# Optimization experiments

Hardware: AMD Instinct MI355X
Metric: run time of the kernel (lower is better)

Reference implementation:

```python
import jax, jax.numpy as jnp
from jax import lax

D_MODEL = 1024
BATCH = 16
SEQ = 256
DEPTH = 2
DEC_BATCH = 2
DEC_SEQ = 4096
PAST_LEN = 512

GRID_W = 64
HEAD_DIM = 64
N_HEADS_A = 16
N_KV_A = 4
WINDOW = 128
BLOCK = 128
N_HEADS_B = 16
WIN_R = 8
WIN_C = 16
D_FF = 2816
CONV_W = 3
ROPE_BASE = 10000.0
EPS = 1e-6
SCALE = HEAD_DIM ** -0.5
N_A = (DEPTH + 1) // 2
N_B = DEPTH // 2


def rmsnorm(x, w):
    xf = x.astype(jnp.float32)
    y = xf * lax.rsqrt(jnp.mean(xf * xf, axis=-1, keepdims=True) + EPS)
    return (y * w.astype(jnp.float32)).astype(x.dtype)


def adaln(cond, w_ada, b_ada):
    m = jax.nn.silu(cond) @ w_ada + b_ada
    return [t[:, None, :] for t in jnp.split(m, 6, axis=-1)]


def modulate(h, shift, scale):
    return h * (1 + scale) + shift


def project_qkv(h, w_qkv, qn, kn, n_heads, n_kv):
    b, l, _ = h.shape
    qkv = h @ w_qkv
    q, k, v = jnp.split(qkv, [n_heads * HEAD_DIM, (n_heads + n_kv) * HEAD_DIM], axis=-1)
    q = rmsnorm(q.reshape(b, l, n_heads, HEAD_DIM), qn)
    k = rmsnorm(k.reshape(b, l, n_kv, HEAD_DIM), kn)
    v = v.reshape(b, l, n_kv, HEAD_DIM)
    return q, k, v


def rope_1d(x, pos):
    half = x.shape[-1] // 2
    freqs = ROPE_BASE ** (-jnp.arange(half, dtype=jnp.float32) / half)
    ang = pos.astype(jnp.float32)[:, None] * freqs[None, :]
    cos = jnp.cos(ang)[:, None, :]
    sin = jnp.sin(ang)[:, None, :]
    xf = x.astype(jnp.float32)
    x1, x2 = xf[..., :half], xf[..., half:]
    return jnp.concatenate([x1 * cos - x2 * sin, x2 * cos + x1 * sin], axis=-1).astype(x.dtype)


def rope_2d(x):
    t = jnp.arange(x.shape[1])
    half = HEAD_DIM // 2
    return jnp.concatenate([rope_1d(x[..., :half], t // GRID_W), rope_1d(x[..., half:], t % GRID_W)], axis=-1)


def context_attention(q, k, v, sink):
    b, lc, h, _ = q.shape
    n_kv = k.shape[2]
    g = h // n_kv
    qg = q.reshape(b, lc, n_kv, g, HEAD_DIM)
    s = jnp.einsum('bqkgd,bckd->bkgqc', qg, k).astype(jnp.float32) * SCALE
    if sink is not None:
        sk = jnp.broadcast_to(sink.astype(jnp.float32).reshape(n_kv, g)[None, :, :, None, None], s.shape[:-1] + (1,))
        s = jnp.concatenate([s, sk], axis=-1)
    p = jax.nn.softmax(s, axis=-1)[..., :lc].astype(v.dtype)
    o = jnp.einsum('bkgqc,bckd->bqkgd', p, v)
    return o.reshape(b, lc, h * HEAD_DIM)


def window_attention_latent(q, k, v, kc, vc, sink):
    b, l, h, _ = q.shape
    n_kv = k.shape[2]
    g = h // n_kv
    lc = kc.shape[1]
    nb = l // BLOCK
    qb = q.reshape(b, nb, BLOCK, n_kv, g, HEAD_DIM)
    pad = ((0, 0), (BLOCK, BLOCK), (0, 0), (0, 0))
    kp = jnp.pad(k, pad).reshape(b, nb + 2, BLOCK, n_kv, HEAD_DIM)
    vp = jnp.pad(v, pad).reshape(b, nb + 2, BLOCK, n_kv, HEAD_DIM)
    kb = jnp.concatenate([kp[:, :-2], kp[:, 1:-1], kp[:, 2:]], axis=2)
    vb = jnp.concatenate([vp[:, :-2], vp[:, 1:-1], vp[:, 2:]], axis=2)
    qpos = jnp.arange(nb)[:, None] * BLOCK + jnp.arange(BLOCK)[None, :]
    kpos = jnp.arange(nb)[:, None] * BLOCK - BLOCK + jnp.arange(3 * BLOCK)[None, :]
    valid = (jnp.abs(qpos[:, :, None] - kpos[:, None, :]) <= WINDOW) & (kpos[:, None, :] >= 0) & (kpos[:, None, :] < l)
    s_loc = jnp.einsum('bnqkgd,bnjkd->bkgnqj', qb, kb).astype(jnp.float32) * SCALE
    s_loc = jnp.where(valid[None, None, None], s_loc, -jnp.inf)
    s_ctx = jnp.einsum('bnqkgd,bckd->bkgnqc', qb, kc).astype(jnp.float32) * SCALE
    s_sink = jnp.broadcast_to(sink.astype(jnp.float32).reshape(n_kv, g)[None, :, :, None, None, None], s_loc.shape[:-1] + (1,))
    p = jax.nn.softmax(jnp.concatenate([s_loc, s_ctx, s_sink], axis=-1), axis=-1)
    p_loc = p[..., :3 * BLOCK].astype(v.dtype)
    p_ctx = p[..., 3 * BLOCK:3 * BLOCK + lc].astype(v.dtype)
    o = jnp.einsum('bkgnqj,bnjkd->bnqkgd', p_loc, vb) + jnp.einsum('bkgnqc,bckd->bnqkgd', p_ctx, vc)
    return o.reshape(b, l, h * HEAD_DIM)


def neighborhood_attention_latent(q, k, v, kc, vc, rpb):
    b, l, h, _ = q.shape
    rows = l // GRID_W
    wr = min(WIN_R, rows)
    r = jnp.arange(rows)
    rs = jnp.clip(r - wr // 2, 0, rows - wr)
    key_rows = rs[:, None] + jnp.arange(wr)[None, :]
    qg = q.reshape(b, rows, GRID_W, h, HEAD_DIM)
    kg = k.reshape(b, rows, GRID_W, h, HEAD_DIM)[:, key_rows]
    vg = v.reshape(b, rows, GRID_W, h, HEAD_DIM)[:, key_rows]
    col = jnp.arange(GRID_W)
    cs = jnp.clip(col - WIN_C // 2, 0, GRID_W - WIN_C)
    col_ok = (col[None, :] >= cs[:, None]) & (col[None, :] < cs[:, None] + WIN_C)
    dr = key_rows - r[:, None]
    dc = jnp.clip(col[None, :] - col[:, None], -(WIN_C - 1), WIN_C - 1)
    bias = rpb.astype(jnp.float32)[:, dr[:, None, :, None] + WIN_R - 1, dc[None, :, None, :] + WIN_C - 1]
    s_loc = jnp.einsum('brqhd,brikhd->bhrqik', qg, kg).astype(jnp.float32) * SCALE + bias[None]
    s_loc = jnp.where(col_ok[None, None, None, :, None, :], s_loc, -jnp.inf)
    s_loc = s_loc.reshape(b, h, rows, GRID_W, wr * GRID_W)
    s_ctx = jnp.einsum('brqhd,bchd->bhrqc', qg, kc).astype(jnp.float32) * SCALE
    p = jax.nn.softmax(jnp.concatenate([s_loc, s_ctx], axis=-1), axis=-1)
    p_loc = p[..., :wr * GRID_W].astype(v.dtype)
    p_ctx = p[..., wr * GRID_W:].astype(v.dtype)
    o = jnp.einsum('bhrqj,brjhd->brqhd', p_loc, vg.reshape(b, rows, wr * GRID_W, h, HEAD_DIM))
    o = o + jnp.einsum('bhrqc,bchd->brqhd', p_ctx, vc)
    return o.reshape(b, l, h * HEAD_DIM)


def conv_ffn(h, w_up, conv_w, conv_b, w_down):
    l = h.shape[1]
    u = h @ w_up
    half = CONV_W // 2
    up = jnp.pad(u, ((0, 0), (half, half), (0, 0)))
    u = sum(up[:, o:o + l] * conv_w[o] for o in range(CONV_W)) + conv_b
    gate, val = jnp.split(u, 2, axis=-1)
    return (jax.nn.silu(gate) * val) @ w_down


def setup_inputs(seed: int = 0) -> dict:
    key = jax.random.key(seed)
    ks = jax.random.split(key, 26)
    f32 = jnp.float32

    def nrm(k, shape, scale):
        return jax.random.normal(k, shape, f32) * scale

    qkv_a = (N_HEADS_A + 2 * N_KV_A) * HEAD_DIM
    qkv_b = 3 * N_HEADS_B * HEAD_DIM
    return {
        'x_prompt': nrm(ks[0], (BATCH, SEQ, D_MODEL), 1.0),
        'x_sample': nrm(ks[1], (DEC_BATCH, DEC_SEQ, D_MODEL), 1.0),
        'cache_k_a': nrm(ks[2], (DEC_BATCH, N_A, PAST_LEN, N_KV_A, HEAD_DIM), 1.0),
        'cache_v_a': nrm(ks[3], (DEC_BATCH, N_A, PAST_LEN, N_KV_A, HEAD_DIM), 1.0),
        'cache_k_b': nrm(ks[4], (DEC_BATCH, N_B, PAST_LEN, N_HEADS_B, HEAD_DIM), 1.0),
        'cache_v_b': nrm(ks[5], (DEC_BATCH, N_B, PAST_LEN, N_HEADS_B, HEAD_DIM), 1.0),
        'c': nrm(ks[6], (DEC_BATCH, D_MODEL), 1.0),
        'c_ctx': nrm(ks[7], (D_MODEL,), 1.0),
        'norm_attn_w': 1.0 + nrm(ks[8], (DEPTH, D_MODEL), 0.05),
        'norm_ffn_w': 1.0 + nrm(ks[9], (DEPTH, D_MODEL), 0.05),
        'w_ada': nrm(ks[10], (DEPTH, D_MODEL, 6 * D_MODEL), D_MODEL ** -0.5),
        'b_ada': nrm(ks[11], (DEPTH, 6 * D_MODEL), 0.02),
        'w_qkv_a': nrm(ks[12], (N_A, D_MODEL, qkv_a), D_MODEL ** -0.5),
        'q_norm_a': 1.0 + nrm(ks[13], (N_A, HEAD_DIM), 0.05),
        'k_norm_a': 1.0 + nrm(ks[14], (N_A, HEAD_DIM), 0.05),
        'sink_a': nrm(ks[15], (N_A, N_HEADS_A), 0.5),
        'w_o_a': nrm(ks[16], (N_A, N_HEADS_A * HEAD_DIM, D_MODEL), (N_HEADS_A * HEAD_DIM) ** -0.5),
        'w_qkv_b': nrm(ks[17], (N_B, D_MODEL, qkv_b), D_MODEL ** -0.5),
        'q_norm_b': 1.0 + nrm(ks[18], (N_B, HEAD_DIM), 0.05),
        'k_norm_b': 1.0 + nrm(ks[19], (N_B, HEAD_DIM), 0.05),
        'rpb_b': nrm(ks[20], (N_B, N_HEADS_B, 2 * WIN_R - 1, 2 * WIN_C - 1), 0.5),
        'w_o_b': nrm(ks[21], (N_B, N_HEADS_B * HEAD_DIM, D_MODEL), (N_HEADS_B * HEAD_DIM) ** -0.5),
        'w_up': nrm(ks[22], (DEPTH, D_MODEL, 2 * D_FF), D_MODEL ** -0.5),
        'conv_w': nrm(ks[23], (DEPTH, CONV_W, 2 * D_FF), 0.5),
        'conv_b': nrm(ks[24], (DEPTH, 2 * D_FF), 0.02),
        'w_down': nrm(ks[25], (DEPTH, D_FF, D_MODEL), D_FF ** -0.5),
    }


def reference(x_prompt, x_sample, cache_k_a, cache_v_a, cache_k_b, cache_v_b, c, c_ctx,
              norm_attn_w, norm_ffn_w, w_ada, b_ada,
              w_qkv_a, q_norm_a, k_norm_a, sink_a, w_o_a,
              w_qkv_b, q_norm_b, k_norm_b, rpb_b, w_o_b,
              w_up, conv_w, conv_b, w_down):
    xp = x_prompt
    xs = x_sample
    new_k_a, new_v_a, new_k_b, new_v_b = [], [], [], []
    for i in range(DEPTH):
        j = i // 2
        mp = adaln(c_ctx[None, :], w_ada[i], b_ada[i])
        ms = adaln(c, w_ada[i], b_ada[i])
        hp = modulate(rmsnorm(xp, norm_attn_w[i]), mp[0], mp[1])
        hs = modulate(rmsnorm(xs, norm_attn_w[i]), ms[0], ms[1])
        if i % 2 == 0:
            q, k, v = project_qkv(hp, w_qkv_a[j], q_norm_a[j], k_norm_a[j], N_HEADS_A, N_KV_A)
            op = context_attention(q, k, v, sink_a[j]) @ w_o_a[j]
            new_k_a.append(k)
            new_v_a.append(v)
            q, k, v = project_qkv(hs, w_qkv_a[j], q_norm_a[j], k_norm_a[j], N_HEADS_A, N_KV_A)
            o_s = window_attention_latent(rope_2d(q), rope_2d(k), v, cache_k_a[:, j], cache_v_a[:, j], sink_a[j]) @ w_o_a[j]
        else:
            q, k, v = project_qkv(hp, w_qkv_b[j], q_norm_b[j], k_norm_b[j], N_HEADS_B, N_HEADS_B)
            op = context_attention(q, k, v, None) @ w_o_b[j]
            new_k_b.append(k)
            new_v_b.append(v)
            q, k, v = project_qkv(hs, w_qkv_b[j], q_norm_b[j], k_norm_b[j], N_HEADS_B, N_HEADS_B)
            o_s = neighborhood_attention_latent(q, k, v, cache_k_b[:, j], cache_v_b[:, j], rpb_b[j]) @ w_o_b[j]
        xp = xp + mp[2] * op
        xs = xs + ms[2] * o_s
        hp = modulate(rmsnorm(xp, norm_ffn_w[i]), mp[3], mp[4])
        hs = modulate(rmsnorm(xs, norm_ffn_w[i]), ms[3], ms[4])
        xp = xp + mp[5] * conv_ffn(hp, w_up[i], conv_w[i], conv_b[i], w_down[i])
        xs = xs + ms[5] * conv_ffn(hs, w_up[i], conv_w[i], conv_b[i], w_down[i])
    return (xp, xs, jnp.stack(new_k_a, axis=1), jnp.stack(new_v_a, axis=1), jnp.stack(new_k_b, axis=1), jnp.stack(new_v_b, axis=1))
```

## Files before the change

kernel.hip:

```cpp
#include <hip/hip_runtime.h>
#include <hip/hip_cooperative_groups.h>
#include <cstdio>
#include <cstdint>
namespace cg = cooperative_groups;
namespace pg8 {
#define PG8_LAS __attribute__((address_space(3)))
typedef unsigned short bf16_t;
typedef short bf16x8 __attribute__((ext_vector_type(8)));
typedef float f32x4 __attribute__((ext_vector_type(4)));
typedef unsigned u32x4 __attribute__((ext_vector_type(4)));
constexpr int BM = 256, BK = 64, HALF = 128, HTB = HALF * BK * 2  , STAGE_BYTES = 8 * HTB, NXCD = 8, WGM = 8;

__host__ __device__ __forceinline__ int lds_byte(int r, int c) { const int st = (r >> 4) * 2 + (c >> 5), rr = r & 15, cc = c & 31, ob = rr * 64 + cc * 2; return st * 1024 + (ob ^ (((ob >> 9) & 1) << 5)); }
__host__ __device__ __forceinline__ void stage_rc(int b, int& R, int& C) { const int st = b / 1024, sb = b % 1024, swz = sb ^ (((sb >> 9) & 1) << 5); R = (st >> 1) * 16 + swz / 64; C = (st & 1) * 32 + (swz % 64) / 2; }
__host__ __device__ __forceinline__ int perm32(int rho) { const int n = rho >> 4, i = rho & 15; return 8 * (i >> 2) + 4 * n + (i & 3); }

struct Unit { int pm, pn; };
struct Gemm { const bf16_t* A; const bf16_t* Bt; int M, N, K; };

struct StaticOrder {
    int nM, nN, nwg, G, c;
    __host__ __device__ void init(int M, int N, int G_, int c_) { nM = M / BM; nN = N / BM; nwg = nM * nN; G = G_; c = c_; }
    __host__ __device__ bool next(int i, Unit& u) const {
        const long L = (long)i * G + c; if (L >= nwg) return false;
// ... 315 lines not shown
            for (int bj = 0; bj < 2; ++bj)
#pragma unroll
                for (int n = 0; n < 2; ++n) { const int col = bj * 128 + 32 * wc + 16 * n + 4 * fq;
                    if (fr == 0) *(LAS f32x4*)(xch + (g * 2 + 0) * 256 + col) = (ai == 0 && zr0) ? z4 : acc[ai][bj][0][n];
                    if (fr == 15) *(LAS f32x4*)(xch + (g * 2 + 1) * 256 + col) = (ai == 1 && zr255) ? z4 : acc[ai][bj][3][n]; } }
        asm volatile("s_waitcnt lgkmcnt(0)" ::: "memory"); __builtin_amdgcn_s_barrier(); asm volatile("" ::: "memory");
        const int fbase = u.pn * 128 + 32 * wc + 4 * fq;
#pragma unroll
        for (int n = 0; n < 2; ++n) {
            const int f0 = fbase + 16 * n;
            f32x4 wg[3], wv[3];
#pragma unroll
            for (int o = 0; o < 3; ++o) { wg[o] = *(const f32x4*)(cw + o * DUP + f0); wv[o] = *(const f32x4*)(cw + o * DUP + DFF + f0); }
            const f32x4 bg = *(const f32x4*)(cb + f0), bv = *(const f32x4*)(cb + DFF + f0);
#pragma unroll
            for (int ai = 0; ai < 2; ++ai) {
                const int g = ai * 2 + wr;
                f32x4 bp[2], bn[2];
#pragma unroll
                for (int bj = 0; bj < 2; ++bj) { const int col = bj * 128 + 32 * wc + 16 * n + 4 * fq;
                    bp[bj] = g > 0 ? *(const LAS f32x4*)(xch + ((g - 1) * 2 + 1) * 256 + col) : z4;
                    bn[bj] = g < 3 ? *(const LAS f32x4*)(xch + ((g + 1) * 2 + 0) * 256 + col) : z4; }
#pragma unroll
                for (int m = 0; m < 4; ++m) {
                    f32x4 cv[2];
#pragma unroll
                    for (int bj = 0; bj < 2; ++bj) {
                        f32x4 cur = acc[ai][bj][m][n];
                        if (ai == 0 && m == 0) cur = zr0 ? z4 : cur;
                        if (ai == 1 && m == 3) cur = zr255 ? z4 : cur;
                        f32x4 ps = m > 0 ? acc[ai][bj][m - 1][n] : bp[bj];
                        f32x4 ns = m < 3 ? acc[ai][bj][m + 1][n] : bn[bj];
                        f32x4 tp, tn, pv, nv;
#pragma unroll
                        for (int i = 0; i < 4; ++i) { tp[i] = fr == 15 ? ps[i] : cur[i]; tn[i] = fr == 0 ? ns[i] : cur[i]; }
#pragma unroll
                        for (int i = 0; i < 4; ++i) { pv[i] = __shfl(tp[i], src_prev); nv[i] = __shfl(tn[i], src_next); }
                        const f32x4 w0 = bj ? wv[0] : wg[0], w1 = bj ? wv[1] : wg[1], w2 = bj ? wv[2] : wg[2], bb = bj ? bv : bg;
                        cv[bj] = w0 * pv + w1 * cur + w2 * nv + bb;
                    }
                    f32x4 r;
#pragma unroll
                    for (int i = 0; i < 4; ++i) r[i] = silu_f(cv[0][i]) * cv[1][i];
                    const int R = ai * 128 + wr * 64 + m * 16 + fr;
                    const bool halo = latent && ((ai == 0 && m == 0 && wr == 0 && fr == 0) || (ai == 1 && m == 3 && wr == 1 && fr == 15));
                    if (!halo) { u32x2 w; w.x = cvt_pk_bf16(r[0], r[1]); w.y = cvt_pk_bf16(r[2], r[3]); *(u32x2*)(ACT + (size_t)(grow0 + R) * DFF + f0) = w; }
                }
            }
            asm volatile("" ::: "memory");
        }
    }
};
template <int NKV>
struct EpiQKV {
    static constexpr bool PERM = false, AFTER_DRAIN = false;
    static __device__ __forceinline__ int a_row0(int pm) { return pm * 256; }
    bf16_t* Q; bf16_t* K; bf16_t* VT; float* newk; float* newv; const float* qn; const float* kn; const float* rope;
    __device__ __forceinline__ void operator()(const f32x4 (&acc)[2][2][4][2], const Unit& u, int wr, int wc, int fr, int fq) const {
        constexpr int KLD = NKV * 64;
        const int hs = 4 * u.pn + wc;
        const int rbase = u.pm * 256 + wr * 64 + fr;
        const bool latent = u.pm >= 16;
        if (hs < 16 + NKV) {
            const bool isq = hs < 16;
            const float* nw = isq ? qn : kn;
            f32x4 wn[2][2];
#pragma unroll
            for (int bj = 0; bj < 2; ++bj)
#pragma unroll
                for (int n = 0; n < 2; ++n) wn[bj][n] = *(const f32x4*)(nw + 32 * bj + 16 * n + 4 * fq);
#pragma unroll
            for (int ai = 0; ai < 2; ++ai)
#pragma unroll
                for (int m = 0; m < 4; ++m) {
                    const int row = rbase + ai * 128 + m * 16;
                    f32x4 v[2][2]; float ss = 0.f;
#pragma unroll
                    for (int bj = 0; bj < 2; ++bj)
#pragma unroll
                        for (int n = 0; n < 2; ++n) { v[bj][n] = acc[ai][bj][m][n]; const f32x4 t = v[bj][n] * v[bj][n]; ss += (t[0] + t[1]) + (t[2] + t[3]); }
                    ss += __shfl_xor(ss, 16); ss += __shfl_xor(ss, 32);
                    const float rinv = rsqrtf(ss * (1.0f / 64.0f) + EPSN);
#pragma unroll
                    for (int bj = 0; bj < 2; ++bj)
#pragma unroll
                        for (int n = 0; n < 2; ++n) v[bj][n] = v[bj][n] * rinv * wn[bj][n];
                    if (latent && NKV == 4) {
                        const int pr = ((row - NCTXROWS) & 4095) >> 6, pc = row & 63;
#pragma unroll
                        for (int bj = 0; bj < 2; ++bj) {
                            const int pos = bj ? pc : pr;
                            const f32x4* t = (const f32x4*)(rope + (pos * 16 + 4 * fq) * 2);
                            const f32x4 t0 = t[0], t1 = t[1];
                            const f32x4 cs = (f32x4){t0[0], t0[2], t1[0], t1[2]}, sn = (f32x4){t0[1], t0[3], t1[1], t1[3]};
                            const f32x4 x1 = v[bj][0], x2 = v[bj][1];
                            v[bj][0] = x1 * cs - x2 * sn; v[bj][1] = x2 * cs + x1 * sn;
                        }
                    }
                    if (isq) {
                        bf16_t* p = Q + (size_t)row * DM + hs * 64 + 4 * fq;
#pragma unroll
                        for (int bj = 0; bj < 2; ++bj)
#pragma unroll
                            for (int n = 0; n < 2; ++n) { u32x2 w; w.x = cvt_pk_bf16(v[bj][n][0], v[bj][n][1]); w.y = cvt_pk_bf16(v[bj][n][2], v[bj][n][3]); *(u32x2*)(p + 32 * bj + 16 * n) = w; }
                    } else {
                        const int kvh = hs - 16;
                        bf16_t* p = K + (size_t)row * KLD + kvh * 64 + 4 * fq;
#pragma unroll
                        for (int bj = 0; bj < 2; ++bj)
#pragma unroll
                            for (int n = 0; n < 2; ++n) { u32x2 w; w.x = cvt_pk_bf16(v[bj][n][0], v[bj][n][1]); w.y = cvt_pk_bf16(v[bj][n][2], v[bj][n][3]); *(u32x2*)(p + 32 * bj + 16 * n) = w; }
                        if (!latent) {
                            float* o = newk + (size_t)row * KLD + kvh * 64 + 4 * fq;
#pragma unroll
                            for (int bj = 0; bj < 2; ++bj)
#pragma unroll
                                for (int n = 0; n < 2; ++n) *(f32x4*)(o + 32 * bj + 16 * n) = v[bj][n];
                        }
                    }
                    asm volatile("" ::: "memory");
                }
        } else {
            const int kvh = hs - 16 - NKV;
#pragma unroll
            for (int ai = 0; ai < 2; ++ai)
#pragma unroll
                for (int m = 0; m < 4; ++m) {
                    const int row = rbase + ai * 128 + m * 16;
                    bf16_t* p = VT + ((size_t)(row >> 5) * NKV + kvh) * 2048 + (row & 31) + (4 * fq) * 32;
#pragma unroll
                    for (int bj = 0; bj < 2; ++bj)
#pragma unroll
                        for (int n = 0; n < 2; ++n)
#pragma unroll
                            for (int i = 0; i < 4; ++i) p[(32 * bj + 16 * n + i) * 32] = (bf16_t)f2bf(acc[ai][bj][m][n][i]);
                    if (!latent) {
                        float* o = newv + (size_t)row * KLD + kvh * 64 + 4 * fq;
#pragma unroll
                        for (int bj = 0; bj < 2; ++bj)
#pragma unroll
                            for (int n = 0; n < 2; ++n) *(f32x4*)(o + 32 * bj + 16 * n) = acc[ai][bj][m][n];
                    }
                    asm volatile("" ::: "memory");
                }
        }
    }
};

struct AttnState { f32x4 o[2][4]; float m[2]; float l[2]; };
#define MFMA16(a, b, c) __builtin_amdgcn_mfma_f32_16x16x32_bf16((a), (b), (c), 0, 0, 0)
struct KVFrag { bf16x8 kf[2][2]; bf16x8 vf[4]; };
__device__ __forceinline__ void attn_load(KVFrag& f, const bf16_t* kp, int kld, const bf16_t* vp, int fr, int fq) {
#pragma unroll
    for (int t = 0; t < 2; ++t)
#pragma unroll
        for (int h2 = 0; h2 < 2; ++h2) f.kf[t][h2] = *(const bf16x8*)(kp + (size_t)(16 * t + fr) * kld + 32 * h2 + 8 * fq);
#pragma unroll
    for (int dt = 0; dt < 4; ++dt) { const bf16_t* v = vp + (16 * dt + fr) * 32 + 4 * fq; const u32x2 lo = *(const u32x2*)v, hi = *(const u32x2*)(v + 16);
        f.vf[dt] = __builtin_bit_cast(bf16x8, ((u32x4){lo.x, lo.y, hi.x, hi.y})); }
}
template <int MASK>
__device__ __forceinline__ void attn_compute(AttnState& st, const bf16x8 (&qf)[2][2], const KVFrag& f, int fr, int fq, int mk0, int mk1, const LAS float* bias) {
#pragma unroll
    for (int qb = 0; qb < 2; ++qb) {
        f32x4 s0 = (f32x4){0.f, 0.f, 0.f, 0.f}, s1 = (f32x4){0.f, 0.f, 0.f, 0.f};
        s0 = MFMA16(f.kf[0][0], qf[qb][0], s0); s0 = MFMA16(f.kf[0][1], qf[qb][1], s0);
        s1 = MFMA16(f.kf[1][0], qf[qb][0], s1); s1 = MFMA16(f.kf[1][1], qf[qb][1], s1);
        float sv[8];
#pragma unroll
        for (int j = 0; j < 4; ++j) { sv[j] = s0[j] * SCL2; sv[4 + j] = s1[j] * SCL2; }
        if (MASK == 1) {
            const int d0 = mk0 + 4 * fq - 16 * qb - fr;
#pragma unroll
            for (int t = 0; t < 2; ++t)
#pragma unroll
                for (int j = 0; j < 4; ++j) { const int df = d0 + 16 * t + j; if (df > 128 || df < -128) sv[4 * t + j] = -INFINITY; }
        }
        if (MASK == 2) {
            const int qc = mk1 + 16 * qb + fr; int cs = qc - 8; cs = cs < 0 ? 0 : (cs > 48 ? 48 : cs);
#pragma unroll
            for (int t = 0; t < 2; ++t)
#pragma unroll
                for (int j = 0; j < 4; ++j) { const int kc = mk0 + 16 * t + 4 * fq + j; const bool ok = (kc >= cs) && (kc < cs + 16);
                    int bi = kc - qc + 15; bi = bi < 0 ? 0 : (bi > 30 ? 30 : bi);
                    const float bv = bias[bi];
                    sv[4 * t + j] = ok ? sv[4 * t + j] + bv : -INFINITY; }
        }
        float cmax = fmaxf(fmaxf(fmaxf(sv[0], sv[1]), fmaxf(sv[2], sv[3])), fmaxf(fmaxf(sv[4], sv[5]), fmaxf(sv[6], sv[7])));
        cmax = fmaxf(cmax, __shfl_xor(cmax, 16)); cmax = fmaxf(cmax, __shfl_xor(cmax, 32));
        const float mnew = fmaxf(st.m[qb], cmax);
        const float msafe = (mnew == -INFINITY) ? 0.f : mnew;
        const float alpha = fast_exp2(st.m[qb] - msafe);
        st.m[qb] = mnew;
        float p[8]; float ps = 0.f;
#pragma unroll
        for (int j = 0; j < 8; ++j) { p[j] = fast_exp2(sv[j] - msafe); ps += p[j]; }
        st.l[qb] = st.l[qb] * alpha + ps;
        u32x4 pw; pw.x = cvt_pk_bf16(p[0], p[1]); pw.y = cvt_pk_bf16(p[2], p[3]); pw.z = cvt_pk_bf16(p[4], p[5]); pw.w = cvt_pk_bf16(p[6], p[7]);
        const bf16x8 pf = __builtin_bit_cast(bf16x8, pw);
#pragma unroll
        for (int dt = 0; dt < 4; ++dt) { st.o[qb][dt] = st.o[qb][dt] * alpha; st.o[qb][dt] = MFMA16(f.vf[dt], pf, st.o[qb][dt]); }
    }
}
__device__ __forceinline__ void attn_init(AttnState& st, bf16x8 (&qf)[2][2], const bf16_t* Q, int qrow0, int head, int fr, int fq) {
#pragma unroll
    for (int qb = 0; qb < 2; ++qb) { st.m[qb] = -INFINITY; st.l[qb] = 0.f;
#pragma unroll
        for (int dt = 0; dt < 4; ++dt) st.o[qb][dt] = (f32x4){0.f, 0.f, 0.f, 0.f};
#pragma unroll
        for (int h2 = 0; h2 < 2; ++h2) qf[qb][h2] = *(const bf16x8*)(Q + (size_t)(qrow0 + 16 * qb + fr) * DM + head * 64 + 32 * h2 + 8 * fq); }
}
__device__ __forceinline__ void attn_finish(AttnState& st, bf16_t* O, int qrow0, int head, int fr, int fq, bool has_sink, float sink) {
#pragma unroll
    for (int qb = 0; qb < 2; ++qb) {
        float l = st.l[qb]; l += __shfl_xor(l, 16); l += __shfl_xor(l, 32);
        if (has_sink) l += fast_exp2(sink * LOG2E - st.m[qb]);
        const float inv = 1.0f / l;
        bf16_t* o = O + (size_t)(qrow0 + 16 * qb + fr) * DM + head * 64 + 4 * fq;
#pragma unroll
        for (int dt = 0; dt < 4; ++dt) { const f32x4 v = st.o[qb][dt] * inv; u32x2 w; w.x = cvt_pk_bf16(v[0], v[1]); w.y = cvt_pk_bf16(v[2], v[3]); *(u32x2*)(o + 16 * dt) = w; }
    }
}
__device__ __forceinline__ void attn_phase_a(const bf16_t* Q, const bf16_t* K, const bf16_t* VT, const bf16_t* Kc, const bf16_t* VTc, const float* sinkp, bf16_t* O, int gw, int ngw, int lane) {
    const int fr = lane & 15, fq = lane >> 4;
    for (int t = gw; t < 4096; t += ngw) {
        const int b = t >> 11, rem = t & 2047, kvh = rem >> 9, rem2 = rem & 511, qblk = ((rem2 >> 3) << 1) | (rem2 & 1), g = (rem2 & 7) >> 1;
        const int head = kvh * 4 + g, qpos0 = qblk * 32, seq0 = NCTXROWS + b * 4096, qrow0 = seq0 + qpos0;
        AttnState st; bf16x8 qf[2][2]; KVFrag cur, nxt;
        attn_init(st, qf, Q, qrow0, head, fr, fq);
        const int c0 = qblk - 4 < 0 ? 0 : qblk - 4, c1 = qblk + 4 > 127 ? 127 : qblk + 4;
        const bf16_t* kcp = Kc + (size_t)(b * 512) * 256 + kvh * 64; const bf16_t* vcp = VTc + (size_t)(b * 16 * 4 + kvh) * 2048;
        const bf16_t* klp = K + (size_t)seq0 * 256 + kvh * 64; const bf16_t* vlp = VT + (size_t)((seq0 >> 5) * 4 + kvh) * 2048;
        attn_load(cur, kcp, 256, vcp, fr, fq);
        for (int c = 0; c < 16; ++c) {
            if (c < 15) attn_load(nxt, kcp + (size_t)(32 * (c + 1)) * 256, 256, vcp + (size_t)(c + 1) * 4 * 2048, fr, fq);
            else attn_load(nxt, klp + (size_t)(32 * c0) * 256, 256, vlp + (size_t)c0 * 4 * 2048, fr, fq);
            attn_compute<0>(st, qf, cur, fr, fq, 0, 0, nullptr);
            cur = nxt;
        }
        for (int c = c0; c <= c1; ++c) {
            if (c < c1) attn_load(nxt, klp + (size_t)(32 * (c + 1)) * 256, 256, vlp + (size_t)(c + 1) * 4 * 2048, fr, fq);
            attn_compute<1>(st, qf, cur, fr, fq, 32 * c - qpos0, 0, nullptr);
            cur = nxt;
        }
        attn_finish(st, O, qrow0, head, fr, fq, true, sinkp[head]);
    }
    for (int t = gw; t < 2048; t += ngw) {
        const int b = t >> 7, rem = t & 127, kvh = rem >> 5, rem2 = rem & 31, qblk = ((rem2 >> 3) << 1) | (rem2 & 1), g = (rem2 & 7) >> 1;
        const int head = kvh * 4 + g, qrow0 = b * 256 + qblk * 32;
        AttnState st; bf16x8 qf[2][2]; KVFrag cur, nxt;
        attn_init(st, qf, Q, qrow0, head, fr, fq);
        const bf16_t* kp = K + (size_t)(b * 256) * 256 + kvh * 64; const bf16_t* vp = VT + (size_t)((b * 8) * 4 + kvh) * 2048;
        attn_load(cur, kp, 256, vp, fr, fq);
        for (int c = 0; c < 8; ++c) {
            if (c < 7) attn_load(nxt, kp + (size_t)(32 * (c + 1)) * 256, 256, vp + (size_t)(c + 1) * 4 * 2048, fr, fq);
            attn_compute<0>(st, qf, cur, fr, fq, 0, 0, nullptr);
            cur = nxt;
        }
        attn_finish(st, O, qrow0, head, fr, fq, true, sinkp[head]);
    }
}
__device__ __forceinline__ void attn_phase_b(const bf16_t* Q, const bf16_t* K, const bf16_t* VT, const bf16_t* Kc, const bf16_t* VTc, const float* rpb, bf16_t* O, int gw, int ngw, int lane, LAS float* btab) {
    const int fr = lane & 15, fq = lane >> 4;
    int cur_head = -1;
    for (int t = gw; t < 4096; t += ngw) {
        const int b = t >> 11, rem = t & 2047, head = rem >> 7, qblk = rem & 127, r = qblk >> 1, half = qblk & 1;
        const int seq0 = NCTXROWS + b * 4096, qrow0 = seq0 + qblk * 32;
        if (head != cur_head) { for (int i = lane; i < 465; i += 64) btab[i] = rpb[head * 465 + i] * LOG2E; cur_head = head; asm volatile("s_waitcnt lgkmcnt(0)" ::: "memory"); }
        AttnState st; bf16x8 qf[2][2]; KVFrag cur, nxt;
        attn_init(st, qf, Q, qrow0, head, fr, fq);
        int rs = r - 4; rs = rs < 0 ? 0 : (rs > 56 ? 56 : rs);
        const bf16_t* kcp = Kc + (size_t)(b * 512) * 1024 + head * 64; const bf16_t* vcp = VTc + (size_t)(b * 16 * 16 + head) * 2048;
        const bf16_t* klp = K + (size_t)(seq0 + rs * 64) * 1024 + head * 64; const bf16_t* vlp = VT + (size_t)(((seq0 + rs * 64) >> 5) * 16 + head) * 2048;
        attn_load(cur, kcp, 1024, vcp, fr, fq);
        for (int c = 0; c < 16; ++c) {
            if (c < 15) attn_load(nxt, kcp + (size_t)(32 * (c + 1)) * 1024, 1024, vcp + (size_t)(c + 1) * 16 * 2048, fr, fq);
            else attn_load(nxt, klp, 1024, vlp, fr, fq);
            attn_compute<0>(st, qf, cur, fr, fq, 0, 0, nullptr);
            cur = nxt;
        }
        for (int c = 0; c < 16; ++c) {
            if (c < 15) attn_load(nxt, klp + (size_t)(32 * (c + 1)) * 1024, 1024, vlp + (size_t)(c + 1) * 16 * 2048, fr, fq);
            attn_compute<2>(st, qf, cur, fr, fq, 32 * (c & 1), 32 * half, btab + (rs + (c >> 1) - r + 7) * 31);
            cur = nxt;
        }
        attn_finish(st, O, qrow0, head, fr, fq, false, 0.f);
    }
    for (int t = gw; t < 2048; t += ngw) {
        const int b = t >> 7, rem = t & 127, head = rem >> 3, qblk = rem & 7;
        const int qrow0 = b * 256 + qblk * 32;
        AttnState st; bf16x8 qf[2][2]; KVFrag cur, nxt;
        attn_init(st, qf, Q, qrow0, head, fr, fq);
        const bf16_t* kp = K + (size_t)(b * 256) * 1024 + head * 64; const bf16_t* vp = VT + (size_t)((b * 8) * 16 + head) * 2048;
        attn_load(cur, kp, 1024, vp, fr, fq);
        for (int c = 0; c < 8; ++c) {
            if (c < 7) attn_load(nxt, kp + (size_t)(32 * (c + 1)) * 1024, 1024, vp + (size_t)(c + 1) * 16 * 2048, fr, fq);
            attn_compute<0>(st, qf, cur, fr, fq, 0, 0, nullptr);
            cur = nxt;
        }
        attn_finish(st, O, qrow0, head, fr, fq, false, 0.f);
    }
}

__device__ __forceinline__ void transpose_item(const float* W, int K, int N, bf16_t* WT, int kb, int nb, int dst_n0, LAS float* scr, int lane) {
    const int k0 = 64 * kb, n0 = 32 * nb;
#pragma unroll 8
    for (int i = 0; i < 32; ++i) { const int kk = 2 * i + (lane >> 5); scr[kk * 33 + (lane & 31)] = W[(size_t)(k0 + kk) * N + n0 + (lane & 31)]; }
    asm volatile("s_waitcnt lgkmcnt(0)" ::: "memory");
    const int c = lane & 7;
#pragma unroll
    for (int j = 0; j < 4; ++j) { const int n = (lane >> 3) + 8 * j; const LAS float* s = scr + (8 * c) * 33 + n;
        u32x4 o; o.x = cvt_pk_bf16(s[0 * 33], s[1 * 33]); o.y = cvt_pk_bf16(s[2 * 33], s[3 * 33]); o.z = cvt_pk_bf16(s[4 * 33], s[5 * 33]); o.w = cvt_pk_bf16(s[6 * 33], s[7 * 33]);
        *(u32x4*)(WT + (size_t)(dst_n0 + n) * K + k0 + 8 * c) = o; }
    asm volatile("s_waitcnt lgkmcnt(0)" ::: "memory");
}
__device__ __forceinline__ int up_perm(int o) { return o < DFF ? 256 * (o / 128) + (o % 128) : 256 * ((o - DFF) / 128) + 128 + ((o - DFF) % 128); }
__device__ __forceinline__ int qkv_perm(int o) { return (o & ~255) + 128 * ((o >> 5) & 1) + 32 * ((o >> 6) & 3); }

__device__ __forceinline__ void prologue(const Args& a, LAS unsigned char* lds, int tid, int lane, int wave) {
    unsigned char* ws = a.ws;
    const int G = gridDim.x, bx = blockIdx.x;
    {
        LAS float* sc = (LAS float*)lds;
        LAS float* red = (LAS float*)(lds + 16384);
        bool have = false;
        for (int it = bx; it < 192; it += G) {
            if (!have) { for (int k = tid; k < 3072; k += NTHR) { const int cnd = k >> 10, kk = k & 1023; const float x = cnd == 0 ? a.in[7][kk] : a.in[6][(cnd - 1) * 1024 + kk]; sc[k] = silu_f(x); } have = true; }
            __syncthreads();
            const int l = it / 96, n0 = (it % 96) * 64;
            const float* W = a.in[10] + (size_t)l * 1024 * 6144 + n0;
            const int c4 = tid & 15, ks = tid >> 4;
            f32x4 a0 = (f32x4){0.f, 0.f, 0.f, 0.f}, a1 = a0, a2 = a0;
#pragma unroll 8
            for (int kk = 0; kk < 32; ++kk) { const int k = ks * 32 + kk; const f32x4 w = *(const f32x4*)(W + (size_t)k * 6144 + 4 * c4);
                a0 += w * sc[k]; a1 += w * sc[1024 + k]; a2 += w * sc[2048 + k]; }
#pragma unroll
            for (int j = 0; j < 4; ++j) { red[(ks * 3 + 0) * 64 + 4 * c4 + j] = a0[j]; red[(ks * 3 + 1) * 64 + 4 * c4 + j] = a1[j]; red[(ks * 3 + 2) * 64 + 4 * c4 + j] = a2[j]; }
            __syncthreads();
            if (tid < 192) { const int cnd = tid >> 6, col = tid & 63; float s = 0.f;
#pragma unroll 8
                for (int q = 0; q < 32; ++q) s += red[(q * 3 + cnd) * 64 + col];
                ((float*)(ws + WS_MOD))[(l * 3 + cnd) * 6144 + n0 + col] = s + a.in[11][l * 6144 + n0 + col]; }
        }
        __syncthreads();
    }
    const int gw = bx * NWAVES + wave, NGW = G * NWAVES;
    const size_t gt = (size_t)bx * NTHR + tid, NT = (size_t)G * NTHR;
    if (gt < 1024) { const int pos = (int)gt >> 4, f = (int)gt & 15; const float freq = exp2f(-(float)f * (13.287712379549449f / 16.0f)); const float ang = (float)pos * freq;
        float* rp = (float*)(ws + WS_ROPE); rp[2 * gt] = cosf(ang); rp[2 * gt + 1] = sinf(ang); }
    {
        LAS float* scr = (LAS float*)(lds + wave * 16384);
        constexpr int I_QA = 16 * 48, I_QB = 16 * 96, I_O = 16 * 32, I_UP = 16 * 176, I_DN = 44 * 32;
        constexpr int NITEMS = I_QA + I_QB + 2 * I_O + 2 * I_UP + 2 * I_DN;
        for (int it = gw; it < NITEMS; it += NGW) {
            int r = it;
            if (r < I_QA) { const int kb = r / 48, nb = r % 48; transpose_item(a.in[12], 1024, 1536, (bf16_t*)(ws + WS_WQKVA), kb, nb, qkv_perm(32 * nb), scr, lane); continue; } r -= I_QA;
            if (r < I_QB) { const int kb = r / 96, nb = r % 96; transpose_item(a.in[17], 1024, 3072, (bf16_t*)(ws + WS_WQKVB), kb, nb, qkv_perm(32 * nb), scr, lane); continue; } r -= I_QB;
            if (r < I_O) { const int kb = r / 32, nb = r % 32; transpose_item(a.in[16], 1024, 1024, (bf16_t*)(ws + WS_WOA), kb, nb, 32 * nb, scr, lane); continue; } r -= I_O;
            if (r < I_O) { const int kb = r / 32, nb = r % 32; transpose_item(a.in[21], 1024, 1024, (bf16_t*)(ws + WS_WOB), kb, nb, 32 * nb, scr, lane); continue; } r -= I_O;
            if (r < 2 * I_UP) { const int l = r / I_UP; r -= l * I_UP; const int kb = r / 176, nb = r % 176;
                transpose_item(a.in[22] + (size_t)l * 1024 * 5632, 1024, 5632, (bf16_t*)(ws + (l ? WS_WUP1 : WS_WUP0)), kb, nb, up_perm(32 * nb), scr, lane); continue; } r -= 2 * I_UP;
            { const int l = r / I_DN; r -= l * I_DN; const int kb = r / 32, nb = r % 32;
                transpose_item(a.in[25] + (size_t)l * 2816 * 1024, 2816, 1024, (bf16_t*)(ws + (l ? WS_WDN1 : WS_WDN0)), kb, nb, 32 * nb, scr, lane); }
        }
    }
    {
        bf16_t* kca = (bf16_t*)(ws + WS_KCA); bf16_t* kcb = (bf16_t*)(ws + WS_KCB); bf16_t* vca = (bf16_t*)(ws + WS_VTCA); bf16_t* vcb = (bf16_t*)(ws + WS_VTCB);
        for (size_t i = gt; i < 262144; i += NT) kca[i] = (bf16_t)f2bf(a.in[2][i]);
        for (size_t i = gt; i < 1048576; i += NT) kcb[i] = (bf16_t)f2bf(a.in[4][i]);
        for (size_t i = gt; i < 262144; i += NT) { const int tt = (int)i & 31, d = ((int)i >> 5) & 63, kvh = ((int)i >> 11) & 3, c = ((int)i >> 13) & 15, b = (int)i >> 17;
            vca[i] = (bf16_t)f2bf(a.in[3][((size_t)(b * 512 + c * 32 + tt) * 4 + kvh) * 64 + d]); }
        for (size_t i = gt; i < 1048576; i += NT) { const int tt = (int)i & 31, d = ((int)i >> 5) & 63, kvh = ((int)i >> 11) & 15, c = ((int)i >> 15) & 15, b = (int)i >> 19;
            vcb[i] = (bf16_t)f2bf(a.in[5][((size_t)(b * 512 + c * 32 + tt) * 16 + kvh) * 64 + d]); }
    }
}
__device__ __forceinline__ void norm_mod_phase(const float* xa, const float* xb, const float* nw, const float* shift, const float* scale, bf16_t* H, int gw, int ngw, int lane) {
    for (int row = gw; row < MTOK; row += ngw) {
        const float* xr = row < NCTXROWS ? xa + (size_t)row * DM : xb + (size_t)(row - NCTXROWS) * DM;
        const int cond = row < NCTXROWS ? 0 : 1 + ((row - NCTXROWS) >> 12);
        f32x4 v[4]; float s = 0.f;
#pragma unroll
        for (int j = 0; j < 4; ++j) { v[j] = *(const f32x4*)(xr + 4 * (lane + 64 * j)); const f32x4 t = v[j] * v[j]; s += (t[0] + t[1]) + (t[2] + t[3]); }
        const float rinv = rsqrtf(wave_sum(s) * (1.0f / DM) + EPSN);
#pragma unroll
        for (int j = 0; j < 4; ++j) { const int col = 4 * (lane + 64 * j);
            const f32x4 w = *(const f32x4*)(nw + col), sc = *(const f32x4*)(scale + cond * 6144 + col), sh = *(const f32x4*)(shift + cond * 6144 + col);
            const f32x4 y = (v[j] * rinv * w) * (sc + 1.0f) + sh;
            u32x2 o; o.x = cvt_pk_bf16(y[0], y[1]); o.y = cvt_pk_bf16(y[2], y[3]);
            *(u32x2*)(H + (size_t)row * DM + col) = o; }
    }
}
__device__ __forceinline__ void conv_act_phase(const bf16_t* U, const float* cw, const float* cb, bf16_t* ACT, size_t gt, size_t nt) {
    for (size_t item = gt; item < (size_t)384 * 352; item += nt) {
        const int rb = (int)(item / 352), fg = (int)(item % 352), r0 = rb * 32, f0 = fg * 8;
        const int pos0 = r0 < NCTXROWS ? (r0 & 255) : (r0 & 4095), L = r0 < NCTXROWS ? 256 : 4096;
        const bool has_prev = pos0 > 0, has_next = pos0 + 32 < L;
        float wg[3][8], wv[3][8], bg[8], bv[8];
#pragma unroll
        for (int o = 0; o < 3; ++o)
#pragma unroll
            for (int j = 0; j < 8; ++j) { wg[o][j] = cw[o * DUP + f0 + j]; wv[o][j] = cw[o * DUP + DFF + f0 + j]; }
#pragma unroll
        for (int j = 0; j < 8; ++j) { bg[j] = cb[f0 + j]; bv[j] = cb[DFF + f0 + j]; }
        const u32x4 z4 = (u32x4){0u, 0u, 0u, 0u};
        const bf16_t* up = U + (size_t)r0 * DUP + f0;
        u32x4 gp = z4, vp = z4, gc, vc, gn, vn;
        if (has_prev) { gp = *(const u32x4*)(up - DUP); vp = *(const u32x4*)(up - DUP + DFF); }
        gc = *(const u32x4*)up; vc = *(const u32x4*)(up + DFF);
        for (int r = 0; r < 32; ++r) {
            gn = z4; vn = z4;
            if (r < 31 || has_next) { gn = *(const u32x4*)(up + (size_t)(r + 1) * DUP); vn = *(const u32x4*)(up + (size_t)(r + 1) * DUP + DFF); }
            float res[8];
#pragma unroll
            for (int q = 0; q < 4; ++q) {
                const float g0 = wg[0][2 * q] * bflo(gp[q]) + wg[1][2 * q] * bflo(gc[q]) + wg[2][2 * q] * bflo(gn[q]) + bg[2 * q];
                const float g1 = wg[0][2 * q + 1] * bfhi(gp[q]) + wg[1][2 * q + 1] * bfhi(gc[q]) + wg[2][2 * q + 1] * bfhi(gn[q]) + bg[2 * q + 1];
                const float v0 = wv[0][2 * q] * bflo(vp[q]) + wv[1][2 * q] * bflo(vc[q]) + wv[2][2 * q] * bflo(vn[q]) + bv[2 * q];
                const float v1 = wv[0][2 * q + 1] * bfhi(vp[q]) + wv[1][2 * q + 1] * bfhi(vc[q]) + wv[2][2 * q + 1] * bfhi(vn[q]) + bv[2 * q + 1];
                res[2 * q] = silu_f(g0) * v0; res[2 * q + 1] = silu_f(g1) * v1;
            }
            u32x4 o; o.x = cvt_pk_bf16(res[0], res[1]); o.y = cvt_pk_bf16(res[2], res[3]); o.z = cvt_pk_bf16(res[4], res[5]); o.w = cvt_pk_bf16(res[6], res[7]);
            *(u32x4*)(ACT + (size_t)(r0 + r) * DFF + f0) = o;
            gp = gc; vp = vc; gc = gn; vc = vn;
        }
    }
}

__global__ void __launch_bounds__(NTHR, 2) mk_fwd(Args a) {
    extern __shared__ __attribute__((aligned(16))) unsigned char lds_raw[];
    cg::grid_group grid = cg::this_grid();
    LAS unsigned char* lds = (LAS unsigned char*)lds_raw;
    const int tid = threadIdx.x, lane = tid & 63, wave = __builtin_amdgcn_readfirstlane(tid >> 6);
    const int G = gridDim.x, bx = blockIdx.x;
    const int gw = bx * NWAVES + wave, NGW = G * NWAVES;
    const size_t gt = (size_t)bx * NTHR + tid, NT = (size_t)G * NTHR;
    unsigned char* ws = a.ws;
    float* out = a.out;
    bf16_t* H = (bf16_t*)(ws + WS_H); bf16_t* ACT = (bf16_t*)(ws + WS_ACT); bf16_t* U = (bf16_t*)(ws + WS_U);
    bf16_t* Qb = (bf16_t*)(ws + WS_Q); bf16_t* Kb = (bf16_t*)(ws + WS_K); bf16_t* VTb = (bf16_t*)(ws + WS_VT); bf16_t* Ob = (bf16_t*)(ws + WS_O);
    const float* rope = (const float*)(ws + WS_ROPE);

#ifndef NO_PRO
    for (int rep = 0; rep < REP_THIN; ++rep) { prologue(a, lds, tid, lane, wave); __syncthreads(); }
#endif
    volatile LAS unsigned* bst = (volatile LAS unsigned*)(lds + 131072 + 64);
    if (tid < 2) bst[tid] = 0u;
    unsigned* barw = (unsigned*)(ws + WS_BAR);
    if (bx == 0) for (int i = tid; i < XCD_BAR_WORDS; i += NTHR) barw[i] = 0u;
    grid.sync();
    const XcdBarrier xbar = xcd_barrier_post(barw, bst);
#define GSYNC() xcd_barrier(xbar)

#pragma unroll 1
    for (int layer = 0; layer < 2; ++layer) {
        const float* mod = (const float*)(ws + WS_MOD) + layer * 3 * 6144;
        const float* xa = layer == 0 ? a.in[0] : out;
        const float* xb = layer == 0 ? a.in[1] : out + (size_t)NCTXROWS * DM;
#ifndef NO_NORM
        for (int rep = 0; rep < REP_THIN; ++rep)
        { int tl = tid; asm volatile("" : "+v"(tl)); const int wv = __builtin_amdgcn_readfirstlane(tl >> 6);
          norm_mod_phase(xa, xb, a.in[8] + layer * DM, mod + 0 * 1024, mod + 1 * 1024, H, bx * NWAVES + wv, NGW, tl & 63); }
#endif
        GSYNC();
#ifndef NO_QKV
        if (layer == 0) {
            pg8::Gemm g{H, (const bf16_t*)(ws + WS_WQKVA), MTOK, 1536, 1024}; pg8::StaticOrder S; int bxl = bx; asm volatile("" : "+s"(bxl)); int tl = tid; asm volatile("" : "+v"(tl)); S.init(MTOK, 1536, G, bxl);
            EpiQKV<4> E{Qb, Kb, VTb, out + OUT_KA, out + OUT_VA, a.in[13], a.in[14], rope};
            pg8::gemm_phase<EpiQKV<4>, pg8::StaticOrder, true, true>(lds, g, S, E, tl);
        } else {
            pg8::Gemm g{H, (const bf16_t*)(ws + WS_WQKVB), MTOK, 3072, 1024}; pg8::StaticOrder S; int bxl = bx; asm volatile("" : "+s"(bxl)); int tl = tid; asm volatile("" : "+v"(tl)); S.init(MTOK, 3072, G, bxl);
            EpiQKV<16> E{Qb, Kb, VTb, out + OUT_KB, out + OUT_VB, a.in[18], a.in[19], rope};
            pg8::gemm_phase<EpiQKV<16>, pg8::StaticOrder, true, true>(lds, g, S, E, tl);
        }
#endif
        GSYNC();
#ifndef NO_ATTN
        for (int rep = 0; rep < REP_ATTN; ++rep)
        { int tl = tid; asm volatile("" : "+v"(tl)); const int wv = __builtin_amdgcn_readfirstlane(tl >> 6); const int gwl = bx * NWAVES + wv;
        if (layer == 0) attn_phase_a(Qb, Kb, VTb, (const bf16_t*)(ws + WS_KCA), (const bf16_t*)(ws + WS_VTCA), a.in[15], Ob, gwl, NGW, tl & 63);
        else attn_phase_b(Qb, Kb, VTb, (const bf16_t*)(ws + WS_KCB), (const bf16_t*)(ws + WS_VTCB), a.in[20], Ob, gwl, NGW, tl & 63, (LAS float*)(lds + wv * 2048)); }
#endif
        GSYNC();
#ifndef NO_OPROJ
        {
            pg8::Gemm g{Ob, (const bf16_t*)(ws + (layer ? WS_WOB : WS_WOA)), MTOK, 1024, 1024}; pg8::StaticOrder S; int bxl = bx; asm volatile("" : "+s"(bxl)); int tl = tid; asm volatile("" : "+v"(tl)); S.init(MTOK, 1024, G, bxl);
            EpiResid E{xa, xb, out, mod + 2 * 1024};
            pg8::gemm_phase<EpiResid, pg8::StaticOrder, true, true>(lds, g, S, E, tl);
        }
#endif
        GSYNC();
#ifndef NO_NORM
        for (int rep = 0; rep < REP_THIN; ++rep)
        { int tl = tid; asm volatile("" : "+v"(tl)); const int wv = __builtin_amdgcn_readfirstlane(tl >> 6);
          norm_mod_phase(out, out + (size_t)NCTXROWS * DM, a.in[9] + layer * DM, mod + 3 * 1024, mod + 4 * 1024, H, bx * NWAVES + wv, NGW, tl & 63); }
#endif
        GSYNC();
#ifndef NO_UP
        {
            pg8::Gemm g{H, (const bf16_t*)(ws + (layer ? WS_WUP1 : WS_WUP0)), 50 * 256, DUP, 1024}; pg8::StaticOrder S; int bxl = bx; asm volatile("" : "+s"(bxl)); int tl = tid; asm volatile("" : "+v"(tl)); S.init(50 * 256, DUP, G, bxl);
            EpiUpConv E{ACT, a.in[23] + (size_t)layer * 3 * DUP, a.in[24] + (size_t)layer * DUP, (LAS float*)(lds + 131072 + 1024)};
            pg8::gemm_phase<EpiUpConv, pg8::StaticOrder, true, true>(lds, g, S, E, tl);
        }
#endif
        GSYNC();
#ifndef NO_DOWN
        {
            pg8::Gemm g{ACT, (const bf16_t*)(ws + (layer ? WS_WDN1 : WS_WDN0)), MTOK, 1024, DFF}; pg8::StaticOrder S; int bxl = bx; asm volatile("" : "+s"(bxl)); int tl = tid; asm volatile("" : "+v"(tl)); S.init(MTOK, 1024, G, bxl);
            EpiResid E{out, out + (size_t)NCTXROWS * DM, out, mod + 5 * 1024};
            pg8::gemm_phase<EpiResid, pg8::StaticOrder, true, true>(lds, g, S, E, tl);
        }
#endif
        if (layer == 0) GSYNC();
    }
}

extern "C" void kernel_launch(void* const* d_in, const int* in_sizes, int n_in, void* d_out, int out_size, void* d_ws, size_t ws_size, hipStream_t stream) {
    static int grid = 0;
    if (grid == 0) {
        if (n_in != 26 || out_size != 23068672 || ws_size < WS_END) { fprintf(stderr, "kernel_launch: unexpected shapes n_in %d out %d ws %zu\n", n_in, out_size, ws_size); grid = -1; return; }
        int dev = 0, cus = 0, per_cu = 0;
        hipGetDevice(&dev);
        hipDeviceGetAttribute(&cus, hipDeviceAttributeMultiprocessorCount, dev);
        hipFuncSetAttribute((const void*)mk_fwd, hipFuncAttributeMaxDynamicSharedMemorySize, LDS_BYTES);
        hipOccupancyMaxActiveBlocksPerMultiprocessor(&per_cu, (const void*)mk_fwd, NTHR, LDS_BYTES);
        if (per_cu < 1) per_cu = 1;
        grid = cus * per_cu;
    }
    if (grid < 0) return;
    Args a{};
    for (int i = 0; i < 26; ++i) a.in[i] = (const float*)d_in[i];
    a.out = (float*)d_out; a.ws = (unsigned char*)d_ws;
    void* args[] = {&a};
    hipError_t e = hipLaunchCooperativeKernel((const void*)mk_fwd, dim3(grid), dim3(NTHR), args, LDS_BYTES, stream);
    if (e != hipSuccess) fprintf(stderr, "cooperative launch failed: %s (grid %d)\n", hipGetErrorString(e), grid);
}
```

Before: 1.213 ms.

## Share K/V tiles across waves via double-buffered LDS staging in attention

```diff
diff --git a/kernel.hip b/kernel.hip
--- a/kernel.hip
+++ b/kernel.hip
@@ -641,6 +641,123 @@
     }
 }
 
+
+constexpr int KV_LDS_OFF = 16384, KV_BUF_BYTES = 9728, KROW_B = 144, VROW_B = 80, V_OFF = 4608;
+__device__ __forceinline__ u32x4 stage_load(const bf16_t* kp, int kld, const bf16_t* vp, int tid) {
+    if (tid < 256) return *(const u32x4*)(kp + (size_t)(tid >> 3) * kld + (tid & 7) * 8);
+    return *(const u32x4*)(vp + (tid - 256) * 8);
+}
+__device__ __forceinline__ void stage_store(LAS unsigned char* buf, u32x4 v, int tid) {
+    if (tid < 256) *(LAS u32x4*)(buf + (tid >> 3) * KROW_B + (tid & 7) * 16) = v;
+    else { const int e = tid - 256; *(LAS u32x4*)(buf + V_OFF + (e >> 2) * VROW_B + (e & 3) * 16) = v; }
+}
+__device__ __forceinline__ void frag_load(KVFrag& f, const LAS unsigned char* buf, int fr, int fq) {
+#pragma unroll
+    for (int t = 0; t < 2; ++t)
+#pragma unroll
+        for (int h2 = 0; h2 < 2; ++h2) f.kf[t][h2] = *(const LAS bf16x8*)(buf + (16 * t + fr) * KROW_B + 64 * h2 + 16 * fq);
+#pragma unroll
+    for (int dt = 0; dt < 4; ++dt) { const LAS unsigned char* v = buf + V_OFF + (16 * dt + fr) * VROW_B + 8 * fq; const u32x2 lo = *(const LAS u32x2*)v, hi = *(const LAS u32x2*)(v + 32);
+        f.vf[dt] = __builtin_bit_cast(bf16x8, ((u32x4){lo.x, lo.y, hi.x, hi.y})); }
+}
+__device__ __forceinline__ void attn_groups_a(const bf16_t* Q, const bf16_t* K, const bf16_t* VT, const bf16_t* Kc, const bf16_t* VTc, const float* sinkp, bf16_t* O, int vb, int nb, int tid, LAS unsigned char* lds) {
+    const int lane = tid & 63, wave = __builtin_amdgcn_readfirstlane(tid >> 6), fr = lane & 15, fq = lane >> 4;
+    LAS unsigned char* kvb = lds + KV_LDS_OFF;
+    for (int g = vb; g < 512; g += nb) {
+        const int t = g * 8 + wave;
+        const int b = t >> 11, rem = t & 2047, kvh = rem >> 9, rem2 = rem & 511, qp = rem2 >> 3, qblk = (qp << 1) | (rem2 & 1), gh = (rem2 & 7) >> 1;
+        const int head = kvh * 4 + gh, qpos0 = qblk * 32, seq0 = NCTXROWS + b * 4096, qrow0 = seq0 + qpos0;
+        const int cmin = 2 * qp - 4 < 0 ? 0 : 2 * qp - 4, cmax = 2 * qp + 5 > 127 ? 127 : 2 * qp + 5, nsteps = 16 + (cmax - cmin + 1);
+        AttnState st; bf16x8 qf[2][2]; KVFrag f;
+        attn_init(st, qf, Q, qrow0, head, fr, fq);
+        const bf16_t* kcp = Kc + (size_t)(b * 512) * 256 + kvh * 64; const bf16_t* vcp = VTc + (size_t)(b * 16 * 4 + kvh) * 2048;
+        const bf16_t* klp = K + (size_t)seq0 * 256 + kvh * 64; const bf16_t* vlp = VT + (size_t)((seq0 >> 5) * 4 + kvh) * 2048;
+        u32x4 sr = stage_load(kcp, 256, vcp, tid);
+        stage_store(kvb, sr, tid);
+        __syncthreads();
+        for (int i = 0; i < nsteps; ++i) {
+            if (i + 1 < nsteps) { const int j = i + 1;
+                if (j < 16) sr = stage_load(kcp + (size_t)(32 * j) * 256, 256, vcp + (size_t)j * 4 * 2048, tid);
+                else { const int c = cmin + j - 16; sr = stage_load(klp + (size_t)(32 * c) * 256, 256, vlp + (size_t)c * 4 * 2048, tid); } }
+            const LAS unsigned char* buf = kvb + (i & 1) * KV_BUF_BYTES;
+            if (i < 16) { frag_load(f, buf, fr, fq); attn_compute<0>(st, qf, f, fr, fq, 0, 0, nullptr); }
+            else { const int c = cmin + i - 16;
+                if (c >= qblk - 4 && c <= qblk + 4) { frag_load(f, buf, fr, fq); attn_compute<1>(st, qf, f, fr, fq, 32 * c - qpos0, 0, nullptr); } }
+            if (i + 1 < nsteps) stage_store(kvb + ((i + 1) & 1) * KV_BUF_BYTES, sr, tid);
+            __syncthreads();
+        }
+        attn_finish(st, O, qrow0, head, fr, fq, true, sinkp[head]);
+    }
+    for (int g = vb; g < 256; g += nb) {
+        const int t = g * 8 + wave;
+        const int b = t >> 7, rem = t & 127, kvh = rem >> 5, rem2 = rem & 31, qblk = ((rem2 >> 3) << 1) | (rem2 & 1), gh = (rem2 & 7) >> 1;
+        const int head = kvh * 4 + gh, qrow0 = b * 256 + qblk * 32;
+        AttnState st; bf16x8 qf[2][2]; KVFrag f;
+        attn_init(st, qf, Q, qrow0, head, fr, fq);
+        const bf16_t* kp = K + (size_t)(b * 256) * 256 + kvh * 64; const bf16_t* vp = VT + (size_t)((b * 8) * 4 + kvh) * 2048;
+        u32x4 sr = stage_load(kp, 256, vp, tid);
+        stage_store(kvb, sr, tid);
+        __syncthreads();
+        for (int i = 0; i < 8; ++i) {
+            if (i < 7) sr = stage_load(kp + (size_t)(32 * (i + 1)) * 256, 256, vp + (size_t)(i + 1) * 4 * 2048, tid);
+            frag_load(f, kvb + (i & 1) * KV_BUF_BYTES, fr, fq); attn_compute<0>(st, qf, f, fr, fq, 0, 0, nullptr);
+            if (i < 7) stage_store(kvb + ((i + 1) & 1) * KV_BUF_BYTES, sr, tid);
+            __syncthreads();
+        }
+        attn_finish(st, O, qrow0, head, fr, fq, true, sinkp[head]);
+    }
+}
+__device__ __forceinline__ void attn_groups_b(const bf16_t* Q, const bf16_t* K, const bf16_t* VT, const bf16_t* Kc, const bf16_t* VTc, const float* rpb, bf16_t* O, int vb, int nb, int tid, LAS unsigned char* lds) {
+    const int lane = tid & 63, wave = __builtin_amdgcn_readfirstlane(tid >> 6), fr = lane & 15, fq = lane >> 4;
+    LAS unsigned char* kvb = lds + KV_LDS_OFF;
+    LAS float* btab = (LAS float*)(lds + wave * 2048);
+    for (int g = vb; g < 512; g += nb) {
+        const int b = g >> 8, head = (g >> 4) & 15, r0 = 4 * (g & 15), qblk = 2 * r0 + wave, r = r0 + (wave >> 1), half = wave & 1;
+        const int seq0 = NCTXROWS + b * 4096, qrow0 = seq0 + qblk * 32;
+        for (int i = lane; i < 465; i += 64) btab[i] = rpb[head * 465 + i] * LOG2E;
+        int rmin = r0 - 4; rmin = rmin < 0 ? 0 : (rmin > 56 ? 56 : rmin);
+        int rmax = r0 - 1; rmax = (rmax < 0 ? 0 : (rmax > 56 ? 56 : rmax)) + 7;
+        int rs = r - 4; rs = rs < 0 ? 0 : (rs > 56 ? 56 : rs);
+        const int nsteps = 16 + 2 * (rmax - rmin + 1);
+        AttnState st; bf16x8 qf[2][2]; KVFrag f;
+        attn_init(st, qf, Q, qrow0, head, fr, fq);
+        const bf16_t* kcp = Kc + (size_t)(b * 512) * 1024 + head * 64; const bf16_t* vcp = VTc + (size_t)(b * 16 * 16 + head) * 2048;
+        const bf16_t* klp = K + (size_t)(seq0 + rmin * 64) * 1024 + head * 64; const bf16_t* vlp = VT + (size_t)(((seq0 + rmin * 64) >> 5) * 16 + head) * 2048;
+        u32x4 sr = stage_load(kcp, 1024, vcp, tid);
+        stage_store(kvb, sr, tid);
+        __syncthreads();
+        for (int i = 0; i < nsteps; ++i) {
+            if (i + 1 < nsteps) { const int j = i + 1;
+                if (j < 16) sr = stage_load(kcp + (size_t)(32 * j) * 1024, 1024, vcp + (size_t)j * 16 * 2048, tid);
+                else { const int lc = j - 16; sr = stage_load(klp + (size_t)(32 * lc) * 1024, 1024, vlp + (size_t)lc * 16 * 2048, tid); } }
+            const LAS unsigned char* buf = kvb + (i & 1) * KV_BUF_BYTES;
+            if (i < 16) { frag_load(f, buf, fr, fq); attn_compute<0>(st, qf, f, fr, fq, 0, 0, nullptr); }
+            else { const int lc = i - 16, kr = rmin + (lc >> 1);
+                if (kr >= rs && kr <= rs + 7) { frag_load(f, buf, fr, fq); attn_compute<2>(st, qf, f, fr, fq, 32 * (lc & 1), 32 * half, btab + (kr - r + 7) * 31); } }
+            if (i + 1 < nsteps) stage_store(kvb + ((i + 1) & 1) * KV_BUF_BYTES, sr, tid);
+            __syncthreads();
+        }
+        attn_finish(st, O, qrow0, head, fr, fq, false, 0.f);
+    }
+    for (int g = vb; g < 256; g += nb) {
+        const int b = g >> 4, head = g & 15, qblk = wave;
+        const int qrow0 = b * 256 + qblk * 32;
+        AttnState st; bf16x8 qf[2][2]; KVFrag f;
+        attn_init(st, qf, Q, qrow0, head, fr, fq);
+        const bf16_t* kp = K + (size_t)(b * 256) * 1024 + head * 64; const bf16_t* vp = VT + (size_t)((b * 8) * 16 + head) * 2048;
+        u32x4 sr = stage_load(kp, 1024, vp, tid);
+        stage_store(kvb, sr, tid);
+        __syncthreads();
+        for (int i = 0; i < 8; ++i) {
+            if (i < 7) sr = stage_load(kp + (size_t)(32 * (i + 1)) * 1024, 1024, vp + (size_t)(i + 1) * 16 * 2048, tid);
+            frag_load(f, kvb + (i & 1) * KV_BUF_BYTES, fr, fq); attn_compute<0>(st, qf, f, fr, fq, 0, 0, nullptr);
+            if (i < 7) stage_store(kvb + ((i + 1) & 1) * KV_BUF_BYTES, sr, tid);
+            __syncthreads();
+        }
+        attn_finish(st, O, qrow0, head, fr, fq, false, 0.f);
+    }
+}
+
 __device__ __forceinline__ void transpose_item(const float* W, int K, int N, bf16_t* WT, int kb, int nb, int dst_n0, LAS float* scr, int lane) {
     const int k0 = 64 * kb, n0 = 32 * nb;
 #pragma unroll 8
@@ -815,9 +932,9 @@
         GSYNC();
 #ifndef NO_ATTN
         for (int rep = 0; rep < REP_ATTN; ++rep)
-        { int tl = tid; asm volatile("" : "+v"(tl)); const int wv = __builtin_amdgcn_readfirstlane(tl >> 6); const int gwl = bx * NWAVES + wv;
-        if (layer == 0) attn_phase_a(Qb, Kb, VTb, (const bf16_t*)(ws + WS_KCA), (const bf16_t*)(ws + WS_VTCA), a.in[15], Ob, gwl, NGW, tl & 63);
-        else attn_phase_b(Qb, Kb, VTb, (const bf16_t*)(ws + WS_KCB), (const bf16_t*)(ws + WS_VTCB), a.in[20], Ob, gwl, NGW, tl & 63, (LAS float*)(lds + wv * 2048)); }
+        { int tl = tid; asm volatile("" : "+v"(tl));
+        if (layer == 0) attn_groups_a(Qb, Kb, VTb, (const bf16_t*)(ws + WS_KCA), (const bf16_t*)(ws + WS_VTCA), a.in[15], Ob, bx, G, tl, lds);
+        else attn_groups_b(Qb, Kb, VTb, (const bf16_t*)(ws + WS_KCB), (const bf16_t*)(ws + WS_VTCB), a.in[20], Ob, bx, G, tl, lds); }
 #endif
         GSYNC();
 #ifndef NO_OPROJ
```

New measurement: 1.198 ms. About the same (-1.2%).
